# Kernel tuning notes

Hardware: AMD Instinct MI355X
Metric: run time of the kernel (lower is better)

## Reference

```python
import jax, jax.numpy as jnp
from jax import lax
import numpy as np

D_MODEL = 1024
BATCH = 8
SEQ = 4096
DEPTH = 4

HEAD_DIM = 64
N_HEADS_GROUP = 4
GROUP_WIDTH = N_HEADS_GROUP * HEAD_DIM
N_MIXERS = 4
D_MIX = N_MIXERS * GROUP_WIDTH
D_PLE = 256

RWKV_DECAY_RANK = 32
RWKV_ICL_RANK = 32
RWKV_GATE_RANK = 64
RWKV_GN_EPS = 64e-5
RWKV_WIDTHS = (GROUP_WIDTH, GROUP_WIDTH, GROUP_WIDTH, RWKV_DECAY_RANK, RWKV_ICL_RANK, RWKV_GATE_RANK)
D_IN_A = 3 * GROUP_WIDTH + RWKV_DECAY_RANK + RWKV_ICL_RANK + RWKV_GATE_RANK

GLA_KEY_DIM = 32
GLA_QK_WIDTH = N_HEADS_GROUP * GLA_KEY_DIM
GLA_GATE_RANK = 16
GLA_TAU = 16.0
GLA_CHUNK = 64
GLA_WIDTHS = (GLA_QK_WIDTH, GLA_QK_WIDTH, GROUP_WIDTH, GLA_GATE_RANK, GROUP_WIDTH)
D_IN_B = 2 * GLA_QK_WIDTH + 2 * GROUP_WIDTH + GLA_GATE_RANK

MLSTM_CONV = 4
MLSTM_CHUNK = 64
MLSTM_WIDTHS = (GROUP_WIDTH, GROUP_WIDTH, GROUP_WIDTH, GROUP_WIDTH, N_HEADS_GROUP, N_HEADS_GROUP)
D_IN_C = 4 * GROUP_WIDTH + 2 * N_HEADS_GROUP

MLA_Q_RANK = 256
MLA_KV_RANK = 128
MLA_NOPE = 64
MLA_ROPE = 32
MLA_V = HEAD_DIM
MLA_WIDTHS = (MLA_Q_RANK, MLA_KV_RANK, MLA_ROPE)
D_IN_D = MLA_Q_RANK + MLA_KV_RANK + MLA_ROPE
ROPE_THETA = 10000.0
ATTN_BLOCK = 128

D_IN = D_IN_A + D_IN_B + D_IN_C + D_IN_D

N_EXPERT_GROUPS = 4
EXPERTS_PER_GROUP = 8
N_EXPERTS = N_EXPERT_GROUPS * EXPERTS_PER_GROUP
TOP_K = 2
D_EXPERT = 512
MOE_BLOCK = 256

DN_ALPHA = (2.0 * DEPTH) ** 0.25
DN_BETA = (8.0 * DEPTH) ** -0.25
LN_EPS = 1e-5
NORM_EPS = 1e-6


def split_last(t, widths):
    return jnp.split(t, np.cumsum(widths)[:-1].tolist(), axis=-1)


def heads(t, d):
    return t.reshape(t.shape[:-1] + (t.shape[-1] // d, d))


def layer_norm(x, g, b, eps):
    xf = x.astype(jnp.float32)
    xc = xf - jnp.mean(xf, axis=-1, keepdims=True)
    y = xc * lax.rsqrt(jnp.mean(xc * xc, axis=-1, keepdims=True) + eps) * g
    if b is not None:
        y = y + b
    return y.astype(x.dtype)


def rms_norm(x, g, eps):
    xf = x.astype(jnp.float32)
    return (xf * lax.rsqrt(jnp.mean(xf * xf, axis=-1, keepdims=True) + eps) * g).astype(x.dtype)


def token_shift(x):
    return jnp.pad(x, ((0, 0), (1, 0), (0, 0)))[:, :-1]


def causal_depthwise_conv(x, w, b):
    width, ch = w.shape
    y = lax.conv_general_dilated(x, w[:, None, :].astype(x.dtype), window_strides=(1,),
                                 padding=((width - 1, 0),), dimension_numbers=('NWC', 'WIO', 'NWC'),
                                 feature_group_count=ch)
    return y + b


def rope_cos_sin(positions):
    inv_freq = ROPE_THETA ** (-jnp.arange(0, MLA_ROPE, 2, dtype=jnp.float32) / MLA_ROPE)
    ang = positions.astype(jnp.float32)[..., None] * inv_freq
    return jnp.cos(ang), jnp.sin(ang)


def apply_rope(x, cos, sin):
    x1, x2 = jnp.split(x, 2, axis=-1)
    return jnp.concatenate([x1 * cos - x2 * sin, x1 * sin + x2 * cos], axis=-1).astype(x.dtype)


def rwkv7_scan(r, w, k, v, a, b):
    bsz, _, nh, n = r.shape

    def step(state, inp):
        r_t, w_t, k_t, v_t, a_t, b_t = inp
        sa = jnp.einsum('bhvk,bhk->bhv', state, a_t)
        state = state * w_t[:, :, None, :] + sa[..., None] * b_t[:, :, None, :] + v_t[..., None] * k_t[:, :, None, :]
        return state, jnp.einsum('bhvk,bhk->bhv', state, r_t)

    seq = tuple(jnp.moveaxis(t, 1, 0) for t in (r, w, k, v, a, b))
    _, y = lax.scan(step, jnp.zeros((bsz, nh, n, n), jnp.float32), seq)
    return jnp.moveaxis(y, 0, 1)


def rwkv7_group(u, mu, w0, w_up, a0, a_up, g_up, k_k, k_a, r_k, gn_g, gn_b):
    bsz, s, _ = u.shape
    u = u + (token_shift(u) - u) * mu
    r, k, v, wd, ad, gd = split_last(u, RWKV_WIDTHS)
    log_neg_logw = -jax.nn.softplus(-(w0 + jnp.tanh(wd) @ w_up)) - 0.5
    decay = jnp.exp(-jnp.exp(log_neg_logw.astype(jnp.float32)))
    a = jax.nn.sigmoid(a0 + ad @ a_up)
    g = jax.nn.sigmoid(gd) @ g_up
    kk = heads(k * k_k, HEAD_DIM).astype(jnp.float32)
    kk = kk / jnp.maximum(jnp.sqrt(jnp.sum(kk * kk, axis=-1, keepdims=True)), 1e-12)
    k = k * (1.0 + (a - 1.0) * k_a)
    rh, kh, vh, ah = (heads(t, HEAD_DIM).astype(jnp.float32) for t in (r, k, v, a))
    y = rwkv7_scan(rh, heads(decay, HEAD_DIM), kh, vh, -kk, kk * ah)
    y = layer_norm(y, gn_g.reshape(N_HEADS_GROUP, HEAD_DIM), gn_b.reshape(N_HEADS_GROUP, HEAD_DIM), RWKV_GN_EPS)
    y = y + jnp.sum(rh * kh * r_k, axis=-1, keepdims=True) * vh
    return (y.reshape(bsz, s, GROUP_WIDTH) * g).astype(u.dtype)


def gla_chunked(q, k, v, log_a):
    bsz, s, nh, dk = q.shape
    dv = v.shape[-1]
    n = s // GLA_CHUNK

    def chunks(t):
        return jnp.moveaxis(t.astype(jnp.float32).reshape(bsz, n, GLA_CHUNK, nh, t.shape[-1]), 1, 0)

    causal = jnp.tril(jnp.ones((GLA_CHUNK, GLA_CHUNK), dtype=bool))[None, :, :, None, None]

    def step(state, inp):
        qc, kc, vc, lac = inp
        b = jnp.cumsum(lac, axis=1)
        rel = jnp.exp(jnp.where(causal, b[:, :, None] - b[:, None, :], -jnp.inf))
        scores = jnp.einsum('bihd,bjhd,bijhd->bhij', qc, kc, rel)
        o = jnp.einsum('bhij,bjhv->bihv', scores, vc) + jnp.einsum('bihd,bhdv->bihv', qc * jnp.exp(b), state)
        b_end = b[:, -1]
        state = state * jnp.exp(b_end)[..., None] + jnp.einsum('bjhd,bjhv->bhdv', kc * jnp.exp(b_end[:, None] - b), vc)
        return state, o

    _, o = lax.scan(step, jnp.zeros((bsz, nh, dk, dv), jnp.float32), (chunks(q), chunks(k), chunks(v), chunks(log_a)))
    return jnp.moveaxis(o, 0, 1).reshape(bsz, s, nh, dv)


def gla_group(u, alpha_up, alpha_b, norm_g):
    bsz, s, _ = u.shape
    q, k, v, ad, gate = split_last(u, GLA_WIDTHS)
    log_a = jax.nn.log_sigmoid((ad @ alpha_up + alpha_b).astype(jnp.float32)) / GLA_TAU
    o = gla_chunked(heads(q, GLA_KEY_DIM) * GLA_KEY_DIM ** -0.5, heads(k, GLA_KEY_DIM),
                    heads(v, HEAD_DIM), heads(log_a, GLA_KEY_DIM))
    o = rms_norm(o, norm_g.reshape(N_HEADS_GROUP, HEAD_DIM), NORM_EPS)
    return (o.reshape(bsz, s, GROUP_WIDTH) * jax.nn.silu(gate)).astype(u.dtype)


def mlstm_chunked(q, k, v, log_i, log_f):
    bsz, s, nh, d = q.shape
    c = MLSTM_CHUNK
    n = s // c

    def chunks(t):
        return jnp.moveaxis(t.reshape((bsz, n, c) + t.shape[2:]), 1, 0)

    causal = jnp.tril(jnp.ones((c, c), dtype=bool))

    def step(carry, inp):
        mem, nrm, m = carry
        qc, kc, vc, li, lf = inp
        li = jnp.swapaxes(li, 1, 2)
        f_cum = jnp.cumsum(jnp.swapaxes(lf, 1, 2), axis=-1)
        log_w = jnp.where(causal, f_cum[..., :, None] - f_cum[..., None, :] + li[..., None, :], -jnp.inf)
        log_carry = f_cum + m[..., None]
        m_row = jnp.maximum(jnp.max(log_w, axis=-1), log_carry)
        sc = jnp.einsum('bihd,bjhd->bhij', qc, kc) * jnp.exp(log_w - m_row[..., None])
        w_c = jnp.exp(log_carry - m_row)
        num = jnp.einsum('bhij,bjhd->bhid', sc, vc) + w_c[..., None] * jnp.einsum('bihd,bhde->bhie', qc, mem)
        den = jnp.sum(sc, axis=-1) + w_c * jnp.einsum('bihd,bhd->bhi', qc, nrm)
        h = num / jnp.maximum(jnp.abs(den), jnp.exp(-m_row))[..., None]
        f_end = f_cum[..., -1]
        log_kv = f_end[..., None] - f_cum + li
        m_new = jnp.maximum(f_end + m, jnp.max(log_kv, axis=-1))
        kw = jnp.exp(log_kv - m_new[..., None])
        carry_decay = jnp.exp(f_end + m - m_new)
        mem = carry_decay[..., None, None] * mem + jnp.einsum('bhj,bjhd,bjhe->bhde', kw, kc, vc)
        nrm = carry_decay[..., None] * nrm + jnp.einsum('bhj,bjhd->bhd', kw, kc)
        return (mem, nrm, m_new), jnp.swapaxes(h, 1, 2)

    init = (jnp.zeros((bsz, nh, d, d), jnp.float32), jnp.zeros((bsz, nh, d), jnp.float32),
            jnp.zeros((bsz, nh), jnp.float32))
    _, h = lax.scan(step, init, tuple(chunks(t) for t in (q, k, v, log_i, log_f)))
    return jnp.moveaxis(h, 0, 1).reshape(bsz, s, nh, d)


def mlstm_group(u, conv_w, conv_b, i_b, f_b, norm_g):
    bsz, s, _ = u.shape
    q, k, v, o, ig, fg = split_last(u, MLSTM_WIDTHS)
    qk = jax.nn.silu(causal_depthwise_conv(jnp.concatenate([q, k], axis=-1), conv_w, conv_b))
    q, k = jnp.split(qk, 2, axis=-1)
    log_i = (ig + i_b).astype(jnp.float32)
    log_f = jax.nn.log_sigmoid((fg + f_b).astype(jnp.float32))
    h = mlstm_chunked(heads(q, HEAD_DIM).astype(jnp.float32),
                      heads(k, HEAD_DIM).astype(jnp.float32) * HEAD_DIM ** -0.5,
                      heads(v, HEAD_DIM).astype(jnp.float32), log_i, log_f)
    h = layer_norm(h, norm_g.reshape(N_HEADS_GROUP, HEAD_DIM), None, LN_EPS)
    return (h.reshape(bsz, s, GROUP_WIDTH) * jax.nn.sigmoid(o)).astype(u.dtype)


def mla_group(u, cos, sin, q_norm_g, w_uq, kv_norm_g, w_ukv):
    bsz, s, _ = u.shape
    cq, ckv, kr = split_last(u, MLA_WIDTHS)
    q = heads(rms_norm(cq, q_norm_g, NORM_EPS) @ w_uq, MLA_NOPE + MLA_ROPE)
    kv = heads(rms_norm(ckv, kv_norm_g, NORM_EPS) @ w_ukv, MLA_NOPE + MLA_V)
    q_nope, q_rope = jnp.split(q, [MLA_NOPE], axis=-1)
    k_nope, v = jnp.split(kv, [MLA_NOPE], axis=-1)
# ... rest of the reference not shown
```

## Files before the change

### kernel.hip

```cpp
#ifndef CPU_TEST
#include <hip/hip_runtime.h>
#include <cstdio>
#include <cstdint>
#define HD __device__ __forceinline__
#define HDM __device__ __forceinline__
#define LANES 64
#else
#include <cmath>
#include <cstdio>
#include <cstdint>
#include <cstring>
#include <algorithm>
#define HD static inline
#define HDM inline
#define LANES 1
#endif

#define ONE_LAUNCH 1
#ifndef CFG_SMALL
constexpr int BATCH = 8, SEQ = 4096, DM = 1024, DEPTH = 4, DPLE = 256, DEXP = 512;
#else
constexpr int BATCH = 2, SEQ = 256, DM = 128, DEPTH = 2, DPLE = 32, DEXP = 128;
#endif
constexpr int T = BATCH * SEQ;
// ... 731 lines not shown
                const float rc = bf2f(uc[UA_R]), kc = bf2f(uc[UA_K]), vc = bf2f(uc[UA_V]);
                const float rp = first ? 0.f : bf2f(up[UA_R]), kp = first ? 0.f : bf2f(up[UA_K]), vp = first ? 0.f : bf2f(up[UA_V]);
                const float r = rc + (rp - rc) * mur, k = kc + (kp - kc) * muk, v = vc + (vp - vc) * muv;
                const float kkraw = k * kkc; const float ss = wave_sum(kkraw * kkraw); const float kk = kkraw / fmaxf(sqrtf(ss), 1e-12f);
                oR[o] = r; oW[o] = decay; oK[o] = k * (1.f + (a - 1.f) * kac); oV[o] = v; oA[o] = -kk; oB[o] = kk * a; } }
        __syncthreads();
    }
}
#endif

#ifndef CPU_TEST
template <int NT> __device__ __forceinline__ void ln_rows_v(const float* src, const float* g, const float* b, float* dstf, bf16_t* dstb, int lane) {
    f4v x[NT][4];
#pragma unroll
    for (int n = 0; n < NT; ++n)
#pragma unroll
        for (int i = 0; i < 4; ++i) x[n][i] = *(const f4v*)(src + (size_t)n * DM + (i * 64 + lane) * 4);
    float mean[NT], rstd[NT];
#pragma unroll
    for (int n = 0; n < NT; ++n) { float s = 0.f;
#pragma unroll
        for (int i = 0; i < 4; ++i) s += (x[n][i][0] + x[n][i][1]) + (x[n][i][2] + x[n][i][3]);
        mean[n] = wave_sum(s) * (1.f / DM); float q = 0.f;
#pragma unroll
        for (int i = 0; i < 4; ++i) { x[n][i] = x[n][i] - mean[n]; q += (x[n][i][0] * x[n][i][0] + x[n][i][1] * x[n][i][1]) + (x[n][i][2] * x[n][i][2] + x[n][i][3] * x[n][i][3]); }
        rstd[n] = 1.f / sqrtf(wave_sum(q) * (1.f / DM) + LN_EPS); }
#pragma unroll
    for (int i = 0; i < 4; ++i) { const int c = (i * 64 + lane) * 4; const f4v gv = *(const f4v*)(g + c), bv = *(const f4v*)(b + c);
#pragma unroll
        for (int n = 0; n < NT; ++n) { const f4v y = x[n][i] * rstd[n] * gv + bv; *(f4v*)(dstf + (size_t)n * DM + c) = y;
            *(unsigned long long*)(dstb + (size_t)n * DM + c) = (unsigned long long)pk2(y[0], y[1]) | ((unsigned long long)pk2(y[2], y[3]) << 32); } }
}
__device__ __forceinline__ void stage_ln2_v(CtxRef C, int l, int gw, int ngw, int lane) {
    const float* src = WSP(float, WS_X); float* dst = (l == DEPTH - 1) ? C.out : WSP(float, WS_X); bf16_t* xb = WSP(bf16_t, WS_XB);
    const float* g = INF(I_LN2G) + l * DM; const float* b = INF(I_LN2B) + l * DM;
    for (int t = gw * 2; t < T; t += ngw * 2) ln_rows_v<2>(src + (size_t)t * DM, g, b, dst + (size_t)t * DM, xb + (size_t)t * DM, lane);
}
__device__ __forceinline__ float row_sum16(float v) { v += dpp_f(v, 0); v += dpp_f(v, 1); v += dpp_f(v, 2); v += dpp_f(v, 3); return v; }
__device__ __forceinline__ void stage_post_v(CtxRef C, int l, int gw, int ngw, int lane) {
    const bf16_t* u = WSP(bf16_t, WS_U); bf16_t* mix = WSP(bf16_t, WS_MIX);
    const float* YA = WSP(float, WS_YA); const float* YB = WSP(float, WS_YB); const float* YC = WSP(float, WS_YC); const float* DEN = WSP(float, WS_DEN);
    const float* BON = WSP(float, WS_RW_BON); const bf16_t* VS = WSP(bf16_t, WS_RW_VS); const bf16_t* GG = WSP(bf16_t, WS_RW_GG);
    const int h = lane >> 4, c = lane * 4;
    const f4v gng = *(const f4v*)(INF(I_GNG) + l * GW + c), gnb = *(const f4v*)(INF(I_GNB) + l * GW + c), glag = *(const f4v*)(INF(I_GLA_G) + l * GW + c), mlng = *(const f4v*)(INF(I_MLN_G) + l * GW + c);
#pragma unroll 2
    for (int t = gw; t < T; t += ngw) {
        const size_t o = (size_t)t * GW + c;
        const f4v ya = *(const f4v*)(YA + o), yb = *(const f4v*)(YB + o), yc = *(const f4v*)(YC + o);
        const unsigned long long wg = *(const unsigned long long*)(GG + o), wv = *(const unsigned long long*)(VS + o);
        const unsigned long long wgate = *(const unsigned long long*)(u + (size_t)t * DINP + UB_G + c), wo = *(const unsigned long long*)(u + (size_t)t * DINP + UC_O + c);
        const float bon = BON[(size_t)t * 4 + h], den = DEN[(size_t)t * 4 + h];
#define UNP4(w_, a_) const float a_[4] = {__builtin_bit_cast(float, (unsigned)(w_) << 16), __builtin_bit_cast(float, (unsigned)(w_) & 0xffff0000u), __builtin_bit_cast(float, (unsigned)((w_) >> 32) << 16), __builtin_bit_cast(float, (unsigned)((w_) >> 32) & 0xffff0000u)}
        UNP4(wg, g4); UNP4(wv, v4); UNP4(wgate, gate4); UNP4(wo, o4);
#undef UNP4
        float oa[4], ob[4], oc[4];
        {   const float mean = row_sum16((ya[0] + ya[1]) + (ya[2] + ya[3])) * (1.f / 64.f); const f4v d = ya - mean;
            const float rstd = 1.f / sqrtf(row_sum16((d[0] * d[0] + d[1] * d[1]) + (d[2] * d[2] + d[3] * d[3])) * (1.f / 64.f) + RWKV_GN_EPS);
#pragma unroll
            for (int j = 0; j < 4; ++j) oa[j] = (d[j] * rstd * gng[j] + gnb[j] + bon * v4[j]) * g4[j]; }
        {   const float rstd = 1.f / sqrtf(row_sum16((yb[0] * yb[0] + yb[1] * yb[1]) + (yb[2] * yb[2] + yb[3] * yb[3])) * (1.f / 64.f) + NORM_EPS);
#pragma unroll
            for (int j = 0; j < 4; ++j) ob[j] = yb[j] * rstd * glag[j] * siluf_(gate4[j]); }
        {   const float dinv = 1.f / fmaxf(fabsf(den), 1.f); const f4v y = yc * dinv;
            const float mean = row_sum16((y[0] + y[1]) + (y[2] + y[3])) * (1.f / 64.f); const f4v d = y - mean;
            const float rstd = 1.f / sqrtf(row_sum16((d[0] * d[0] + d[1] * d[1]) + (d[2] * d[2] + d[3] * d[3])) * (1.f / 64.f) + LN_EPS);
#pragma unroll
            for (int j = 0; j < 4; ++j) oc[j] = d[j] * rstd * mlng[j] * sigmoidf_(o4[j]); }
        bf16_t* m = mix + (size_t)t * DMIX + c;
        *(unsigned long long*)m = (unsigned long long)pk2(oa[0], oa[1]) | ((unsigned long long)pk2(oa[2], oa[3]) << 32);
        *(unsigned long long*)(m + 256) = (unsigned long long)pk2(ob[0], ob[1]) | ((unsigned long long)pk2(ob[2], ob[3]) << 32);
        *(unsigned long long*)(m + 512) = (unsigned long long)pk2(oc[0], oc[1]) | ((unsigned long long)pk2(oc[2], oc[3]) << 32);
    }
}
__device__ __forceinline__ void stage_gather_v(CtxRef C, int l, int gw, int ngw, int lane) {
    const unsigned* cnt = WSP(unsigned, WS_CTL) + CW_CNT + l * NEXP * 64;
    const int* list = WSP(int, WS_LIST); const int* tokinfo = WSP(int, WS_TOKINFO);
    const bf16_t* xb = WSP(bf16_t, WS_XB); bf16_t* xg = WSP(bf16_t, WS_XG); int* rowinfo = WSP(int, WS_ROWINFO); float* rowgate = WSP(float, WS_ROWGATE);
    int e, be, ce; const int total = moe_lookup(cnt, 0, e, be, ce);
    for (int r0 = gw * 64; r0 < total; r0 += ngw * 64) {
        moe_lookup(cnt, r0, e, be, ce);
        const int slot = r0 - be + lane; int ent = -1; float gate = 0.f;
        if (slot < ce) { ent = list[(size_t)e * T + slot]; gate = ((const float*)tokinfo)[(size_t)(ent >> 1) * 4 + 2 + (ent & 1)]; }
        rowinfo[r0 + lane] = ent; rowgate[r0 + lane] = gate;
#pragma unroll 4
        for (int r = 0; r < 64; ++r) { const int en = __builtin_amdgcn_readlane(ent, r); bf16_t* d = xg + (size_t)(r0 + r) * DM + lane * 8;
            if (en >= 0) { const bf16_t* s = xb + (size_t)(en >> 1) * DM + lane * 8; const u4v a = *(const u4v*)s, b2 = *(const u4v*)(s + 512); *(u4v*)d = a; *(u4v*)(d + 512) = b2; }
            else { const u4v z = {0u, 0u, 0u, 0u}; *(u4v*)d = z; *(u4v*)(d + 512) = z; } }
    }
}
__device__ __forceinline__ void ln1_router_coop(CtxRef C, int l, __attribute__((address_space(3))) unsigned char* lds) {
    int tid = threadIdx.x; asm volatile("" : "+v"(tid));
    const int lane = tid & 63, w = __builtin_amdgcn_readfirstlane(tid >> 6);
    float* X1 = C.out; bf16_t* xb = WSP(bf16_t, WS_XB);
    const float* g = INF(I_LN1G) + l * DM; const float* b = INF(I_LN1B) + l * DM;
    const float* wrg = INF(I_WRG) + (size_t)l * DM * NGRP; const float* brg = INF(I_BRG) + l * NGRP;
    const float* wre = INF(I_WRE) + (size_t)l * DM * NEXP; const float* bre = INF(I_BRE) + l * NEXP;
    unsigned* cnt = WSP(unsigned, WS_CTL) + CW_CNT + l * NEXP * 64;
    int* tokinfo = WSP(int, WS_TOKINFO); int* list = WSP(int, WS_LIST);
    __attribute__((address_space(3))) float* part = (__attribute__((address_space(3))) float*)lds;
    for (int tb0 = blockIdx.x * 128; tb0 < T; tb0 += gridDim.x * 128) {
        for (int i = 0; i < 16; i += 2) { const int t = tb0 + w * 16 + i;
            ln_rows_v<2>(X1 + (size_t)t * DM, g, b, X1 + (size_t)t * DM, xb + (size_t)t * DM, lane); }
        asm volatile("s_waitcnt vmcnt(0)" ::: "memory");
        __syncthreads();
        for (int half = 0; half < 2; ++half) {
            const int t = tb0 + half * 64 + lane;
            float acc[36];
#pragma unroll
            for (int j = 0; j < 36; ++j) acc[j] = 0.f;
            const float* xr = X1 + (size_t)t * DM + 128 * w;
#pragma unroll 1
            for (int k4 = 0; k4 < 32; ++k4) {
                const f4v x = *(const f4v*)(xr + 4 * k4);
#pragma unroll
                for (int kk = 0; kk < 4; ++kk) { const int k = 128 * w + 4 * k4 + kk;
                    typedef __attribute__((address_space(4))) const float cfl; cfl* we = (cfl*)(wre + (size_t)k * NEXP); cfl* wg = (cfl*)(wrg + (size_t)k * NGRP);
#pragma unroll
                    for (int j = 0; j < 4; ++j) acc[j] += x[kk] * wg[j];
#pragma unroll
                    for (int j = 0; j < 32; ++j) acc[4 + j] += x[kk] * we[j]; } }
#pragma unroll
            for (int j = 0; j < 36; ++j) part[(w * 36 + j) * 64 + lane] = acc[j];
            __syncthreads();
            if (w == 0) {
                float lg[NGRP], le[NEXP];
#pragma unroll
                for (int j = 0; j < NGRP; ++j) { float s = brg[j];
#pragma unroll
                    for (int ww = 0; ww < 8; ++ww) s += part[(ww * 36 + j) * 64 + lane]; lg[j] = s; }
#pragma unroll
                for (int j = 0; j < NEXP; ++j) { float s = bre[j];
#pragma unroll
                    for (int ww = 0; ww < 8; ++ww) s += part[(ww * 36 + 4 + j) * 64 + lane]; le[j] = s; }
                int gi = 0; float gm = lg[0];
#pragma unroll
                for (int j = 1; j < NGRP; ++j) if (lg[j] > gm) { gm = lg[j]; gi = j; }
                float gs = 0.f;
#pragma unroll
                for (int j = 0; j < NGRP; ++j) gs += expf(lg[j] - gm);
                const float group_p = 1.f / gs;
                float el[EPG];
#pragma unroll
                for (int j = 0; j < EPG; ++j) { float v = le[j];
#pragma unroll
                    for (int g2 = 1; g2 < NGRP; ++g2) v = (gi == g2) ? le[g2 * EPG + j] : v;
                    el[j] = v; }
                int e0 = 0; float m0 = el[0];
#pragma unroll
                for (int j = 1; j < EPG; ++j) if (el[j] > m0) { m0 = el[j]; e0 = j; }
                int e1 = -1; float m1 = -3.0e38f;
#pragma unroll
                for (int j = 0; j < EPG; ++j) if (j != e0 && el[j] > m1) { m1 = el[j]; e1 = j; }
                const float p1 = expf(m1 - m0); const float g0 = group_p / (1.f + p1), g1 = group_p * p1 / (1.f + p1);
                const int E0 = gi * EPG + e0, E1 = gi * EPG + e1;
                tokinfo[(size_t)t * 4 + 0] = E0; tokinfo[(size_t)t * 4 + 1] = E1;
                ((float*)tokinfo)[(size_t)t * 4 + 2] = g0; ((float*)tokinfo)[(size_t)t * 4 + 3] = g1;
                const unsigned s0 = atomicAdd(cnt + E0 * 64, 1u); list[(size_t)E0 * T + s0] = t * 2 + 0;
                const unsigned s1 = atomicAdd(cnt + E1 * 64, 1u); list[(size_t)E1 * T + s1] = t * 2 + 1;
            }
            __syncthreads();
        }
    }
}
#endif

#ifndef CPU_TEST
namespace pg8 {
#define PG8_LAS __attribute__((address_space(3)))
typedef short bf16x8 __attribute__((ext_vector_type(8)));
typedef float f32x4 __attribute__((ext_vector_type(4)));
constexpr int BM = 256, BK = 64, HALF = 128, HTB = HALF * BK * 2, STAGE_BYTES = 8 * HTB;
__device__ __forceinline__ int lds_byte(int r, int c) { const int st = (r >> 4) * 2 + (c >> 5), rr = r & 15, cc = c & 31, ob = rr * 64 + cc * 2; return st * 1024 + (ob ^ (((ob >> 9) & 1) << 5)); }
__device__ __forceinline__ void stage_rc(int b, int& R, int& C) { const int st = b / 1024, sb = b % 1024, swz = sb ^ (((sb >> 9) & 1) << 5); R = (st >> 1) * 16 + swz / 64; C = (st & 1) * 32 + (swz % 64) / 2; }
__device__ __forceinline__ int perm32(int rho) { const int n = rho >> 4, i = rho & 15; return 8 * (i >> 2) + 4 * n + (i & 3); }
struct Unit { int pm, pn; long aoff, boff; };
struct Gemm { const bf16_t* A; const bf16_t* Bt; int lda, ldb, K; };

template <class F> __device__ __forceinline__ void run_epi(const F& f, const f32x4 (&acc)[2][2][4][2], const Unit& u, int wr, int wc, int fr, int fq) {
#pragma unroll
    for (int ai = 0; ai < 2; ++ai)
#pragma unroll
        for (int m = 0; m < 4; ++m) { const int row = u.pm * BM + ai * HALF + wr * 64 + m * 16 + fr;
            if constexpr (F::MODE == 1) { const int hcol = u.pn * 128 + wc * 32 + 8 * fq; float g[8], up[8];
#pragma unroll
                for (int j = 0; j < 4; ++j) { g[j] = acc[ai][0][m][0][j]; g[4 + j] = acc[ai][0][m][1][j]; up[j] = acc[ai][1][m][0][j]; up[4 + j] = acc[ai][1][m][1][j]; }
                f.put8gu(row, hcol, g, up); }
            else if constexpr (F::PERM) {
#pragma unroll
                for (int bj = 0; bj < 2; ++bj) { const int col = u.pn * BM + bj * HALF + wc * 32 + 8 * fq; float a[8];
#pragma unroll
                    for (int j = 0; j < 4; ++j) { a[j] = acc[ai][bj][m][0][j]; a[4 + j] = acc[ai][bj][m][1][j]; }
                    f.put8(row, col, a); } }
            else {
#pragma unroll
                for (int bj = 0; bj < 2; ++bj)
#pragma unroll
                    for (int n = 0; n < 2; ++n) { const int col = u.pn * BM + bj * HALF + wc * 32 + 16 * n + 4 * fq; float a[4];
#pragma unroll
                        for (int j = 0; j < 4; ++j) a[j] = acc[ai][bj][m][n][j];
                        f.put4(row, col, a); } }
        }
}

template <class Epi, class Sched>
__device__ __forceinline__ void gemm_phase(PG8_LAS unsigned char* lds, const Gemm g, const Sched& S, const Epi& E) {
    int tid = threadIdx.x; asm volatile("" : "+v"(tid));
    const int wid = __builtin_amdgcn_readfirstlane(tid >> 6), lane = tid & 63, wr = wid >> 2, wc = wid & 3, fr = lane & 15, fq = lane >> 4;
    const int K = g.K, nt = K / BK;
    unsigned voffA[2], voffB[2];
#pragma unroll
    for (int i = 0; i < 2; ++i) { int R, C; stage_rc(tid * 16 + i * 8192, R, C); const int Rb = Epi::PERM ? ((R & ~31) + perm32(R & 31)) : R;
        voffA[i] = (unsigned)(R * g.lda + C) * 2u; voffB[i] = (unsigned)(Rb * g.ldb + C) * 2u; }
    const size_t kstep = (size_t)(BK * 2);
    const size_t hstepA = (size_t)HALF * g.lda * 2, hstepB = (size_t)HALF * g.ldb * 2;
    const unsigned ldsw = (unsigned)wid * 1024u;
    const int aoff = lds_byte(wr * 64 + fr, fq * 8), boff = lds_byte(wc * 32 + fr, fq * 8);
#define PG8_SA(b, h) (((b) * 2 + (h)) * HTB)
#define PG8_SB(b, h) ((4 + (b) * 2 + (h)) * HTB)
#define PG8_STAGE(bufoff, gbase, voff) do { _Pragma("unroll") for (int _i = 0; _i < 2; ++_i) \
        __builtin_amdgcn_global_load_lds((const unsigned*)((const char*)(gbase) + (voff)[_i]), (PG8_LAS unsigned*)(lds + (bufoff) + ldsw + _i * 8192), 16, 0, 0); } while (0)
#define PG8_LDA(dst, b, h) do { _Pragma("unroll") for (int m = 0; m < 4; ++m) _Pragma("unroll") for (int k = 0; k < 2; ++k) dst[m][k] = *(const PG8_LAS bf16x8*)(lds + PG8_SA(b, h) + aoff + m * 2048 + k * 1024); } while (0)
#define PG8_LDB(dst, b, h) do { _Pragma("unroll") for (int n = 0; n < 2; ++n) _Pragma("unroll") for (int k = 0; k < 2; ++k) dst[n][k] = *(const PG8_LAS bf16x8*)(lds + PG8_SB(b, h) + boff + n * 2048 + k * 1024); } while (0)
#define PG8_MMA(ai, bj, At, Bt) do { __builtin_amdgcn_s_setprio(1); _Pragma("unroll") for (int m = 0; m < 4; ++m) _Pragma("unroll") for (int n = 0; n < 2; ++n) _Pragma("unroll") for (int k = 0; k < 2; ++k) \
        acc[ai][bj][m][n] = __builtin_amdgcn_mfma_f32_16x16x32_bf16(Bt[n][k], At[m][k], acc[ai][bj][m][n], 0, 0, 0); __builtin_amdgcn_s_setprio(0); } while (0)
#define PG8_WAIT_V(n) asm volatile("s_waitcnt vmcnt(" #n ")" ::: "memory")
#define PG8_WAIT_L(n) asm volatile("s_waitcnt lgkmcnt(" #n ")" ::: "memory")
#define PG8_BAR __builtin_amdgcn_s_barrier()
#define PG8_SCHED __builtin_amdgcn_sched_barrier(0)
    Unit cur, nxt; int ui = 0;
    if (!S.next(0, cur)) return;
    f32x4 acc[2][2][4][2];
#pragma unroll
    for (int a = 0; a < 2; ++a)
#pragma unroll
        for (int b = 0; b < 2; ++b)
#pragma unroll
            for (int m = 0; m < 4; ++m)
#pragma unroll
                for (int n = 0; n < 2; ++n) acc[a][b][m][n] = (f32x4){0.f, 0.f, 0.f, 0.f};
    bf16x8 At[4][2], B0[2][2], B1[2][2];
    const char* cA = (const char*)g.A + cur.aoff; const char* cB = (const char*)g.Bt + cur.boff;
    PG8_STAGE(PG8_SB(0, 0), cB, voffB); PG8_STAGE(PG8_SB(0, 1), cB + hstepB, voffB); PG8_STAGE(PG8_SA(0, 0), cA, voffA); PG8_STAGE(PG8_SA(0, 1), cA + hstepA, voffA);
    if (wr == 1) PG8_BAR;
    PG8_WAIT_V(2); PG8_BAR;
    PG8_STAGE(PG8_SB(1, 0), cB + kstep, voffB); PG8_STAGE(PG8_SA(1, 0), cA + kstep, voffA); PG8_STAGE(PG8_SB(1, 1), cB + hstepB + kstep, voffB);
    PG8_WAIT_V(6); PG8_BAR;
    for (;;) {
        const bool has_next = S.next(ui + 1, nxt);
        const char* nA = has_next ? (const char*)g.A + nxt.aoff : cA; const char* nB = has_next ? (const char*)g.Bt + nxt.boff : cB;
_Pragma("unroll 1")
        for (int t = 0; t < nt; t += 2) {
            const bool last = (t == nt - 2);
            const char* a1 = cA + (size_t)(t + 1) * kstep;
            const char* a2 = last ? nA : cA + (size_t)(t + 2) * kstep; const char* b2 = last ? nB : cB + (size_t)(t + 2) * kstep;
            const char* a3 = a2 + kstep; const char* b3 = b2 + kstep;
            PG8_LDB(B0, 0, 0); PG8_LDB(B1, 0, 1); PG8_SCHED; PG8_LDA(At, 0, 0); PG8_STAGE(PG8_SA(1, 1), a1 + hstepA, voffA);
            PG8_WAIT_V(8); PG8_WAIT_L(0); PG8_BAR; PG8_MMA(0, 0, At, B0); PG8_MMA(0, 1, At, B1); PG8_BAR; PG8_SCHED;
            PG8_LDA(At, 0, 1); PG8_STAGE(PG8_SB(0, 0), b2, voffB); PG8_STAGE(PG8_SB(0, 1), b2 + hstepB, voffB); PG8_STAGE(PG8_SA(0, 0), a2, voffA);
            PG8_WAIT_V(8); PG8_WAIT_L(0); PG8_BAR; PG8_MMA(1, 0, At, B0); PG8_MMA(1, 1, At, B1); PG8_BAR; PG8_SCHED;
            PG8_LDB(B0, 1, 0); PG8_LDB(B1, 1, 1); PG8_SCHED; PG8_LDA(At, 1, 0); PG8_STAGE(PG8_SA(0, 1), a2 + hstepA, voffA);
            PG8_WAIT_V(8); PG8_WAIT_L(0); PG8_BAR; PG8_MMA(0, 0, At, B0); PG8_MMA(0, 1, At, B1); PG8_BAR; PG8_SCHED;
            PG8_LDA(At, 1, 1); PG8_STAGE(PG8_SB(1, 0), b3, voffB); PG8_STAGE(PG8_SB(1, 1), b3 + hstepB, voffB); PG8_STAGE(PG8_SA(1, 0), a3, voffA);
            PG8_WAIT_V(8); PG8_WAIT_L(0); PG8_BAR; PG8_MMA(1, 0, At, B0); PG8_MMA(1, 1, At, B1); PG8_BAR; PG8_SCHED;
        }
        if (wr == 0) PG8_BAR;
        run_epi(E, acc, cur, wr, wc, fr, fq);
        if (!has_next) break;
#pragma unroll
        for (int a = 0; a < 2; ++a)
#pragma unroll
            for (int b = 0; b < 2; ++b)
#pragma unroll
                for (int m = 0; m < 4; ++m)
#pragma unroll
                    for (int n = 0; n < 2; ++n) acc[a][b][m][n] = (f32x4){0.f, 0.f, 0.f, 0.f};
        cur = nxt; cA = nA; cB = nB; ++ui;
        if (wr == 1) PG8_BAR;
    }
    PG8_WAIT_V(0);
    PG8_BAR;
#undef PG8_SA
#undef PG8_SB
#undef PG8_STAGE
#undef PG8_LDA
#undef PG8_LDB
#undef PG8_MMA
#undef PG8_WAIT_V
#undef PG8_WAIT_L
#undef PG8_BAR
#undef PG8_SCHED
}
struct DenseOrder {
    int nM, nN, G, c; long astep, bstep;
    __device__ __forceinline__ bool next(int i, Unit& u) const {
        const long L = (long)i * G + c; if (L >= (long)nM * nN) return false;
        const int w = (int)L; const int nig = 8 * nN, gid = w / nig, fm = gid * 8, gsz = (nM - fm) < 8 ? (nM - fm) : 8;
        u.pm = fm + ((w % nig) % gsz); u.pn = (w % nig) / gsz; u.aoff = (long)u.pm * astep; u.boff = (long)u.pn * bstep; return true; }
};
struct MoeOrder {
    const PG8_LAS int* tbl; int nM, nN, G, c; long astep, bstep, estep;
    __device__ __forceinline__ bool next(int i, Unit& u) const {
        const long L = (long)i * G + c; if (L >= (long)nM * nN) return false;
        const int w = (int)L; u.pm = w / nN; u.pn = w % nN; const int e = tbl[u.pm];
        u.aoff = (long)u.pm * astep; u.boff = (long)e * estep + (long)u.pn * bstep; return true; }
};
}
#endif

#ifndef CPU_TEST
namespace att {
typedef short bf16x8 __attribute__((ext_vector_type(8)));
typedef short s16x4 __attribute__((ext_vector_type(4)));
typedef float f32x16 __attribute__((ext_vector_type(16)));
typedef float f32x2_t __attribute__((ext_vector_type(2))); typedef __bf16 bf16x2_t __attribute__((ext_vector_type(2)));
typedef unsigned u32x4 __attribute__((ext_vector_type(4)));
typedef unsigned u32x2 __attribute__((ext_vector_type(2)));
#define ATT_LAS __attribute__((address_space(3)))
#define BAR_LDS() asm volatile("s_waitcnt lgkmcnt(0)\n\ts_barrier" ::: "memory")
constexpr int KP = 104, VP = 68;
constexpr int KBUF = 64 * KP * 2, VBUF = 64 * VP * 2;
constexpr int LDS_NEED = 2 * KBUF + 2 * VBUF;
__device__ __forceinline__ unsigned cvtpk(float lo, float hi) { f32x2_t v = {lo, hi}; bf16x2_t b = __builtin_convertvector(v, bf16x2_t); return __builtin_bit_cast(unsigned, b); }
__device__ __forceinline__ int crow(int r, int hi) { return (r & 3) + 8 * (r >> 2) + 4 * hi; }
__device__ __forceinline__ u32x4 scale8(const u32x4& w, float s) { u32x4 o;
#pragma unroll
    for (int j = 0; j < 4; ++j) o[j] = cvtpk(__builtin_bit_cast(float, w[j] << 16) * s, __builtin_bit_cast(float, w[j] & 0xffff0000u) * s);
    return o; }
__device__ __forceinline__ void unit(ATT_LAS unsigned char* lds, const bf16_t* Q, const bf16_t* K, const bf16_t* V, const float* rstd, bf16_t* mix, int b, int h, int qb) {
    int tid = threadIdx.x; asm volatile("" : "+v"(tid));
    const int lane = tid & 63, w = __builtin_amdgcn_readfirstlane(tid >> 6), r32 = lane & 31, hi = lane >> 5;
    const size_t tb = (size_t)b * SEQ;
    const int q = qb * 256 + w * 32 + r32;
    bf16x8 qr[6];
    { const bf16_t* qrow = Q + (tb + q) * 384 + h * 96 + 8 * hi;
#pragma unroll
      for (int ks = 0; ks < 6; ++ks) qr[ks] = *(const bf16x8*)(qrow + 16 * ks); }
    f32x16 o0, o1;
#pragma unroll
    for (int r = 0; r < 16; ++r) { o0[r] = 0.f; o1[r] = 0.f; }
    float lsum = 0.f;
    const int NT = 4 * (qb + 1);
    const int kr0 = tid / 12, kp0 = tid % 12, kr1 = (tid + 512) / 12, kp1 = (tid + 512) % 12; const bool has1 = tid < 256;
    const int vk = tid >> 3, vp = tid & 7;
    const bf16_t* gK0 = K + (tb + kr0) * 384 + h * 96 + kp0 * 8; const bf16_t* gK1 = has1 ? K + (tb + kr1) * 384 + h * 96 + kp1 * 8 : gK0;
    const bf16_t* gV = V + (tb + vk) * 256 + h * 64 + vp * 8;
    struct StageSet { u32x4 k0, k1, v; };
    StageSet SA, SB; SA.k1 = (u32x4){0u, 0u, 0u, 0u}; SB.k1 = SA.k1;
#define ATT_LOAD(S, tile) do { const size_t adv = (size_t)(tile) * 64; S.k0 = *(const u32x4*)(gK0 + adv * 384); S.k1 = *(const u32x4*)(gK1 + adv * 384); S.v = *(const u32x4*)(gV + adv * 256); } while (0)
#define ATT_WRITE(S, buf) do { \
        *(ATT_LAS u32x4*)(lds + (buf) * KBUF + (kr0 * KP + kp0 * 8) * 2) = S.k0; \
        if (has1) *(ATT_LAS u32x4*)(lds + (buf) * KBUF + (kr1 * KP + kp1 * 8) * 2) = S.k1; \
        ATT_LAS unsigned short* vt_ = (ATT_LAS unsigned short*)(lds + 2 * KBUF + (buf) * VBUF); \
        _Pragma("unroll") for (int j = 0; j < 4; ++j) { vt_[(8 * vp + 2 * j) * VP + vk] = (unsigned short)(S.v[j] & 0xffffu); vt_[(8 * vp + 2 * j + 1) * VP + vk] = (unsigned short)(S.v[j] >> 16); } } while (0)
    ATT_LOAD(SA, 0); ATT_WRITE(SA, 0); ATT_LOAD(SB, 1); ATT_LOAD(SA, 2);
    BAR_LDS();
    float mref = 0.f;
    f32x16 negm;
#pragma unroll
    for (int r = 0; r < 16; ++r) negm[r] = 0.f;
#define ATT_STEP(t, SW) do { const int buf = (t) & 1; \
          \
        bf16x8 kf0[6], kf1[6]; \
        { ATT_LAS const unsigned char* kb = lds + buf * KBUF + (r32 * KP + 8 * hi) * 2; \
// ... 624 lines not shown

__global__ void __launch_bounds__(NWAVES * 64, 2) mega(Args args) {
    extern __shared__ __attribute__((aligned(16))) unsigned char lds_raw[];
    LAS unsigned char* lds = (LAS unsigned char*)lds_raw;
    const int G = gridDim.x, bx = blockIdx.x;
    const int ngw = G * NWAVES;
    volatile LAS unsigned* MISC = (volatile LAS unsigned*)(lds + MISC_OFF);
    for (int i = threadIdx.x; i < (LDS_BYTES - RING_BYTES) / 4; i += NWAVES * 64) ((LAS unsigned*)(lds + RING_BYTES))[i] = 0u;
    __syncthreads();
    XcdBarrier bar = xcd_barrier_post((unsigned*)(args.C.ws + WS_CTL) + CW_BAR, MISC + 8);
    LAS int* tbl = (LAS int*)(lds + RING_BYTES + 1024);
    const int lo = args.ph_lo, hi = args.ph_hi;

    for (int l = 0; l < DEPTH; ++l) {
        const int p0 = l * PH_PER_LAYER;
#ifndef PHASE_MASK
#define PHASE_MASK 0x1FFF
#endif
#define IN(k) (((PHASE_MASK >> (k)) & 1) && lo <= p0 + (k) && p0 + (k) < hi)
#define LAUNDER() const __attribute__((address_space(4))) Args* ap_ = (const __attribute__((address_space(4))) Args*)__builtin_amdgcn_kernarg_segment_ptr(); asm volatile("" : "+s"(ap_)); CtxRef C = ap_->C; \
        int bxl_ = blockIdx.x; asm volatile("" : "+s"(bxl_)); const int bx = bxl_;     \
        int tid = threadIdx.x; asm volatile("" : "+v"(tid)); const int lane = tid & 63; const int wave = __builtin_amdgcn_readfirstlane(tid >> 6); const int gw = bx * NWAVES + wave; (void)gw; (void)lane; \
        wsh_t wsh = (wsh_t)(lds + wave * 16384); (void)wsh
#define SEAM(k) do { if (p0 + (k) + 1 < hi) xcd_barrier(bar); } while (0)
        if (IN(0)) { LAUNDER(); stage_convert(C, l, gw, ngw, lane, wsh); SEAM(0); }
        if (IN(1)) { LAUNDER();
            pg8::Gemm g{WSP(bf16_t, WS_XB), WSP(bf16_t, WS_WIN), DM, DM, DM};
            pg8::DenseOrder S{T / 256, DINP / 256, G, bx, (long)256 * DM * 2, (long)256 * DM * 2};
            EpiU E{WSP(bf16_t, WS_U)};
            pg8::gemm_phase(lds, g, S, E); SEAM(1); }
        if (IN(2)) { LAUNDER();
            {   pg8::Gemm g{WSP(bf16_t, WS_U) + UD_CQ, WSP(bf16_t, WS_WUQ), DINP, 256, 256};
                pg8::DenseOrder S{T / 256, 2, G, bx, (long)256 * DINP * 2, (long)256 * 256 * 2};
                EpiQ E{WSP(float, WS_ROPE), WSP(bf16_t, WS_AQ)};
                pg8::gemm_phase(lds, g, S, E); }
            {   pg8::Gemm g{WSP(bf16_t, WS_U) + UD_CKV, WSP(bf16_t, WS_WUKV), DINP, 256, 256};
                pg8::DenseOrder S{T / 256, 2, G, bx, (long)256 * DINP * 2, (long)256 * 256 * 2};
                EpiKV E{WSP(bf16_t, WS_AK), WSP(bf16_t, WS_AV)};
                pg8::gemm_phase(lds, g, S, E); }
            __syncthreads();
            SEAM(2); }
        if (IN(3)) { LAUNDER();
            mla_token_pass(C, gw, ngw, lane);
            __syncthreads();
            lin::stage1_units<0>(lds, C, l, bx, G);
            lin::stage1_units<1>(lds, C, l, bx, G);
            for (int uu = bx; uu < BATCH * NH * (SEQ / 64); uu += G) { const int bh = uu / (SEQ / 64), ch = uu % (SEQ / 64); rw7::stage1_unit(lds, C, l, bh >> 2, bh & 3, ch); }
            SEAM(3); }
        if (IN(4)) { LAUNDER();
            if (bx < 32) rw7::stage2_run(lds, C, bx >> 2, bx & 3);
            else if (bx < 64) lin::stage2_run<0>(lds, C, (bx - 32) >> 2, (bx - 32) & 3);
            else if (bx < 96) lin::stage2_run<1>(lds, C, (bx - 64) >> 2, (bx - 64) & 3);
            else {
                LAS int* slot = (LAS int*)(lds + RING_BYTES + 512);
                unsigned* ctr = WSP(unsigned, WS_CTL) + CW_ATT + l * 64;
                constexpr int NQB = SEQ / 256, NUNIT = BATCH * NH * NQB;
                for (;;) {
                    if (tid == 0) *slot = (int)atomicAdd(ctr, 1u);
                    __syncthreads();
                    const int uidx = *slot;
                    __syncthreads();
                    if (uidx >= NUNIT) break;
                    const int qb = NQB - 1 - uidx / (BATCH * NH), bh = uidx % (BATCH * NH);
                    att::unit(lds, WSP(bf16_t, WS_AQ), WSP(bf16_t, WS_AK), WSP(bf16_t, WS_AV), WSP(float, WS_RSTD), WSP(bf16_t, WS_MIX), bh >> 2, bh & 3, qb);
                }
            }
            __syncthreads();
            convert_moe_queue(C, l, lane, wsh);
            SEAM(4); }
        if (IN(5)) { LAUNDER(); stage_post_v(C, l, gw, ngw, lane); SEAM(5); }
        if (IN(6)) { LAUNDER();
            pg8::Gemm g{WSP(bf16_t, WS_MIX), WSP(bf16_t, WS_WOUT), DMIX, DMIX, DMIX};
            pg8::DenseOrder S{T / 256, DM / 256, G, bx, (long)256 * DMIX * 2, (long)256 * DMIX * 2};
            EpiPre1 E{l == 0 ? INF(I_X) : WSP(float, WS_X), C.out};
            pg8::gemm_phase(lds, g, S, E); SEAM(6); }
        if (IN(7)) { LAUNDER(); ln1_router_coop(C, l, lds); SEAM(7); }
        if (IN(8)) { LAUNDER();
            stage_gather_v(C, l, gw, ngw, lane);
            pg8::Gemm g{WSP(bf16_t, WS_PB), WSP(bf16_t, WS_WP), DPLE, DPLE, DPLE};
            pg8::DenseOrder S{T / 256, DM / 256, G, bx, (long)256 * DPLE * 2, (long)256 * DPLE * 2};
            EpiPP E{WSP(bf16_t, WS_PP)};
            pg8::gemm_phase(lds, g, S, E); SEAM(8); }
        if (IN(9)) { LAUNDER();
            pg8::Gemm g{WSP(bf16_t, WS_XG), WSP(bf16_t, WS_WGU), DM, DM, DM};
            const int ntile = moe_fill_table(C, l, tbl, tid);
            pg8::MoeOrder S{tbl, ntile, 2 * DEXP / 256, G, bx, (long)256 * DM * 2, (long)256 * DM * 2, (long)2 * DEXP * DM * 2};
            EpiH E{WSP(bf16_t, WS_H)};
            pg8::gemm_phase(lds, g, S, E); SEAM(9); }
        if (IN(10)) { LAUNDER();
            pg8::Gemm g{WSP(bf16_t, WS_H), WSP(bf16_t, WS_WD), DEXP, DEXP, DEXP};
            const int ntile = moe_fill_table(C, l, tbl, tid);
            pg8::MoeOrder S{tbl, ntile, DM / 256, G, bx, (long)256 * DEXP * 2, (long)256 * DEXP * 2, (long)DM * DEXP * 2};
            EpiY E{WSP(int, WS_ROWINFO), WSP(float, WS_ROWGATE), WSP(bf16_t, WS_YBUF)};
            pg8::gemm_phase(lds, g, S, E); SEAM(10); }
        if (IN(11)) { LAUNDER();
            pg8::Gemm g{WSP(bf16_t, WS_XB), WSP(bf16_t, WS_WPG), DM, DM, DM};
            pg8::DenseOrder S{T / 256, DM / 256, G, bx, (long)256 * DM * 2, (long)256 * DM * 2};
            EpiPre2 E{C.out, WSP(bf16_t, WS_YBUF), WSP(bf16_t, WS_PP), INF(I_PLEBG) + l * DM, WSP(float, WS_X)};
            pg8::gemm_phase(lds, g, S, E); SEAM(11); }
        if (IN(12)) { LAUNDER(); stage_ln2_v(C, l, gw, ngw, lane); SEAM(12); }
#undef IN
#undef SEAM
    }
}

extern "C" void kernel_launch(void* const* d_in, const int* in_sizes, int n_in, void* d_out, int out_size, void* d_ws, size_t ws_size, hipStream_t stream) {
    static int grid = 0;
    if (grid == 0) {
        if (n_in != N_IN || out_size != T * DM || ws_size < WS_END) { fprintf(stderr, "kernel_launch: bad sizes n_in %d out %d ws %zu need %zu\n", n_in, out_size, ws_size, (size_t)WS_END); grid = -1; return; }
        int dev = 0, cus = 0, per_cu = 0;
        hipGetDevice(&dev); hipDeviceGetAttribute(&cus, hipDeviceAttributeMultiprocessorCount, dev);
        if (hipFuncSetAttribute((const void*)mega, hipFuncAttributeMaxDynamicSharedMemorySize, LDS_BYTES) != hipSuccess) { fprintf(stderr, "hipFuncSetAttribute failed\n"); grid = -1; return; }
        if (hipOccupancyMaxActiveBlocksPerMultiprocessor(&per_cu, (const void*)mega, NWAVES * 64, LDS_BYTES) != hipSuccess || per_cu < 1) { fprintf(stderr, "occupancy query: %d\n", per_cu); }
        (void)hipGetLastError();
        grid = cus;
    }
    if (grid < 0) return;
    hipMemsetAsync((char*)d_ws + WS_CTL, 0, CTL_BYTES, stream);
    Args a{};
    for (int i = 0; i < N_IN; ++i) a.C.in[i] = d_in[i];
    a.C.out = (float*)d_out; a.C.ws = (unsigned char*)d_ws;
#ifndef ONE_LAUNCH
    for (int ph = 0; ph < NPHASES; ++ph) { a.ph_lo = ph; a.ph_hi = ph + 1; hipLaunchKernelGGL(mega, dim3(grid), dim3(NWAVES * 64), LDS_BYTES, stream, a); }
#else
    a.ph_lo = 0; a.ph_hi = NPHASES; hipLaunchKernelGGL(mega, dim3(grid), dim3(NWAVES * 64), LDS_BYTES, stream, a);
#endif
}
#else
template <class E> static void cpu_gemm(const bf16_t* A, int lda, const bf16_t* Bt, int ldb, int K, int M, int N, const E& e, const int* base = nullptr, long estep = 0) {
    for (int row = 0; row < M; ++row) {
        const bf16_t* B = Bt;
        if (base) B = Bt + (size_t)moe_expert_of_row(base, row) * estep;
        if constexpr (E::MODE == 1) {
            for (int hc = 0; hc < N / 2; hc += 8) { float g[8], u[8];
                for (int j = 0; j < 8; ++j) { float ag = 0.f, au = 0.f; const bf16_t* bg = B + (size_t)rowmap(1, hc + j) * ldb; const bf16_t* bu = B + (size_t)rowmap(2, hc + j) * ldb;
                    for (int k = 0; k < K; ++k) { const float a = bf2f(A[(size_t)row * lda + k]); ag += a * bf2f(bg[k]); au += a * bf2f(bu[k]); } g[j] = ag; u[j] = au; }
                e.put8gu(row, hc, g, u); }
        } else if constexpr (E::PERM) {
            for (int c = 0; c < N; c += 8) { float a8[8];
                for (int j = 0; j < 8; ++j) { float acc = 0.f; for (int k = 0; k < K; ++k) acc += bf2f(A[(size_t)row * lda + k]) * bf2f(B[(size_t)(c + j) * ldb + k]); a8[j] = acc; }
                e.put8(row, c, a8); }
        } else {
            for (int c = 0; c < N; c += 4) { float a4[4];
                for (int j = 0; j < 4; ++j) { float acc = 0.f; for (int k = 0; k < K; ++k) acc += bf2f(A[(size_t)row * lda + k]) * bf2f(B[(size_t)(c + j) * ldb + k]); a4[j] = acc; }
                e.put4(row, c, a4); }
        }
    }
}
static void cpu_forward(CtxRef C) {
    static float shbuf[4096];
    for (int l = 0; l < DEPTH; ++l) {
        stage_convert(C, l, 0, 1, 0, shbuf);
        { EpiU E{WSP(bf16_t, WS_U)}; cpu_gemm(WSP(bf16_t, WS_XB), DM, WSP(bf16_t, WS_WIN), DM, DM, T, DINP, E); }
        stage_prep(C, l, 0, 1, 0, shbuf);
        for (int b = 0; b < BATCH; ++b) for (int h = 0; h < NH; ++h) {
            for (int v = 0; v < 64; ++v) { rwkv_scan_thread(C, b, h, v); gla_scan_thread(C, b, h, v); }
            for (int e = 0; e < 65; ++e) mlstm_scan_thread(C, b, h, e);
            for (int q = 0; q < SEQ; ++q) attn_thread(C, b, h, q, q); }
        stage_post(C, l, 0, 1, 0);
        { EpiPre1 E{l == 0 ? INF(I_X) : WSP(float, WS_X), C.out}; cpu_gemm(WSP(bf16_t, WS_MIX), DMIX, WSP(bf16_t, WS_WOUT), DMIX, DMIX, T, DM, E); }
        stage_ln1_router(C, l, 0, 1, 0, shbuf);
        stage_gather(C, l, 0, 1, 0);
        { EpiPP E{WSP(bf16_t, WS_PP)}; cpu_gemm(WSP(bf16_t, WS_PB), DPLE, WSP(bf16_t, WS_WP), DPLE, DPLE, T, DM, E); }
        int base[NEXP + 1]; moe_bases(C, l, base);
        { EpiH E{WSP(bf16_t, WS_H)}; cpu_gemm(WSP(bf16_t, WS_XG), DM, WSP(bf16_t, WS_WGU), DM, DM, base[NEXP], 2 * DEXP, E, base, (long)2 * DEXP * DM); }
        { EpiY E{WSP(int, WS_ROWINFO), WSP(float, WS_ROWGATE), WSP(bf16_t, WS_YBUF)}; cpu_gemm(WSP(bf16_t, WS_H), DEXP, WSP(bf16_t, WS_WD), DEXP, DEXP, base[NEXP], DM, E, base, (long)DM * DEXP); }
        { EpiPre2 E{C.out, WSP(bf16_t, WS_YBUF), WSP(bf16_t, WS_PP), INF(I_PLEBG) + l * DM, WSP(float, WS_X)}; cpu_gemm(WSP(bf16_t, WS_XB), DM, WSP(bf16_t, WS_WPG), DM, DM, T, DM, E); }
        stage_ln2(C, l, 0, 1, 0);
    }
}
#endif
// ... 1 lines not shown
```

Measured before the change: 7.107 ms.

## Fuse MoE token gather into gate/up GEMM via per-row indexed LDS staging

Drops the separate copy of routed token rows into a packed gather buffer and has the expert gate/up GEMM load A rows straight from the normalized activations, using a per-tile row-to-token table held in LDS. This removes a full write and re-read of the gathered activation matrix each layer. The cost is per-row address computation in the pipelined staging loop, and padding rows now read token 0 instead of zeros. The rowtok table is filled for at most 5 units per block, which assumes each block processes no more than 5 tiles.

```diff
diff --git a/kernel.hip b/kernel.hip
--- a/kernel.hip
+++ b/kernel.hip
@@ -837,10 +837,6 @@
         const int slot = r0 - be + lane; int ent = -1; float gate = 0.f;
         if (slot < ce) { ent = list[(size_t)e * T + slot]; gate = ((const float*)tokinfo)[(size_t)(ent >> 1) * 4 + 2 + (ent & 1)]; }
         rowinfo[r0 + lane] = ent; rowgate[r0 + lane] = gate;
-#pragma unroll 4
-        for (int r = 0; r < 64; ++r) { const int en = __builtin_amdgcn_readlane(ent, r); bf16_t* d = xg + (size_t)(r0 + r) * DM + lane * 8;
-            if (en >= 0) { const bf16_t* s = xb + (size_t)(en >> 1) * DM + lane * 8; const u4v a = *(const u4v*)s, b2 = *(const u4v*)(s + 512); *(u4v*)d = a; *(u4v*)(d + 512) = b2; }
-            else { const u4v z = {0u, 0u, 0u, 0u}; *(u4v*)d = z; *(u4v*)(d + 512) = z; } }
     }
 }
 __device__ __forceinline__ void ln1_router_coop(CtxRef C, int l, __attribute__((address_space(3))) unsigned char* lds) {
@@ -957,15 +953,21 @@
         }
 }
 
-template <class Epi, class Sched>
-__device__ __forceinline__ void gemm_phase(PG8_LAS unsigned char* lds, const Gemm g, const Sched& S, const Epi& E) {
+template <class Epi, class Sched, bool GATHER = false>
+__device__ __forceinline__ void gemm_phase(PG8_LAS unsigned char* lds, const Gemm g, const Sched& S, const Epi& E, const PG8_LAS int* rowtok = nullptr) {
     int tid = threadIdx.x; asm volatile("" : "+v"(tid));
     const int wid = __builtin_amdgcn_readfirstlane(tid >> 6), lane = tid & 63, wr = wid >> 2, wc = wid & 3, fr = lane & 15, fq = lane >> 4;
     const int K = g.K, nt = K / BK;
-    unsigned voffA[2], voffB[2];
+    unsigned voffA[2], voffB[2]; int rowA[2];
 #pragma unroll
     for (int i = 0; i < 2; ++i) { int R, C; stage_rc(tid * 16 + i * 8192, R, C); const int Rb = Epi::PERM ? ((R & ~31) + perm32(R & 31)) : R;
-        voffA[i] = (unsigned)(R * g.lda + C) * 2u; voffB[i] = (unsigned)(Rb * g.ldb + C) * 2u; }
+        voffA[i] = GATHER ? (unsigned)C * 2u : (unsigned)(R * g.lda + C) * 2u; voffB[i] = (unsigned)(Rb * g.ldb + C) * 2u; rowA[i] = R; }
+    unsigned gc[2][2], gn[2][2];
+#define PG8_GOFF(dst, uidx) do { _Pragma("unroll") for (int h_ = 0; h_ < 2; ++h_) _Pragma("unroll") for (int i_ = 0; i_ < 2; ++i_) \
+        dst[h_][i_] = (unsigned)rowtok[(uidx) * 256 + 128 * h_ + rowA[i_]] * (unsigned)(g.lda * 2) + voffA[i_]; } while (0)
+#define PG8_STAGEA(bufoff, kptr, h, NX) do { if constexpr (GATHER) { _Pragma("unroll") for (int _i = 0; _i < 2; ++_i) \
+            __builtin_amdgcn_global_load_lds((const unsigned*)((const char*)(kptr) + ((NX) ? gn[h][_i] : gc[h][_i])), (PG8_LAS unsigned*)(lds + (bufoff) + ldsw + _i * 8192), 16, 0, 0); } \
+        else PG8_STAGE(bufoff, (const char*)(kptr) + ((h) ? hstepA : 0), voffA); } while (0)
     const size_t kstep = (size_t)(BK * 2);
     const size_t hstepA = (size_t)HALF * g.lda * 2, hstepB = (size_t)HALF * g.ldb * 2;
     const unsigned ldsw = (unsigned)wid * 1024u;
@@ -995,27 +997,29 @@
                 for (int n = 0; n < 2; ++n) acc[a][b][m][n] = (f32x4){0.f, 0.f, 0.f, 0.f};
     bf16x8 At[4][2], B0[2][2], B1[2][2];
     const char* cA = (const char*)g.A + cur.aoff; const char* cB = (const char*)g.Bt + cur.boff;
-    PG8_STAGE(PG8_SB(0, 0), cB, voffB); PG8_STAGE(PG8_SB(0, 1), cB + hstepB, voffB); PG8_STAGE(PG8_SA(0, 0), cA, voffA); PG8_STAGE(PG8_SA(0, 1), cA + hstepA, voffA);
+    if constexpr (GATHER) { PG8_GOFF(gc, 0); }
+    PG8_STAGE(PG8_SB(0, 0), cB, voffB); PG8_STAGE(PG8_SB(0, 1), cB + hstepB, voffB); PG8_STAGEA(PG8_SA(0, 0), cA, 0, false); PG8_STAGEA(PG8_SA(0, 1), cA, 1, false);
     if (wr == 1) PG8_BAR;
     PG8_WAIT_V(2); PG8_BAR;
-    PG8_STAGE(PG8_SB(1, 0), cB + kstep, voffB); PG8_STAGE(PG8_SA(1, 0), cA + kstep, voffA); PG8_STAGE(PG8_SB(1, 1), cB + hstepB + kstep, voffB);
+    PG8_STAGE(PG8_SB(1, 0), cB + kstep, voffB); PG8_STAGEA(PG8_SA(1, 0), cA + kstep, 0, false); PG8_STAGE(PG8_SB(1, 1), cB + hstepB + kstep, voffB);
     PG8_WAIT_V(6); PG8_BAR;
     for (;;) {
         const bool has_next = S.next(ui + 1, nxt);
         const char* nA = has_next ? (const char*)g.A + nxt.aoff : cA; const char* nB = has_next ? (const char*)g.Bt + nxt.boff : cB;
+        if constexpr (GATHER) { if (has_next) { PG8_GOFF(gn, ui + 1); } else { _Pragma("unroll") for (int h_ = 0; h_ < 2; ++h_) _Pragma("unroll") for (int i_ = 0; i_ < 2; ++i_) gn[h_][i_] = gc[h_][i_]; } }
 _Pragma("unroll 1")
         for (int t = 0; t < nt; t += 2) {
             const bool last = (t == nt - 2);
             const char* a1 = cA + (size_t)(t + 1) * kstep;
             const char* a2 = last ? nA : cA + (size_t)(t + 2) * kstep; const char* b2 = last ? nB : cB + (size_t)(t + 2) * kstep;
             const char* a3 = a2 + kstep; const char* b3 = b2 + kstep;
-            PG8_LDB(B0, 0, 0); PG8_LDB(B1, 0, 1); PG8_SCHED; PG8_LDA(At, 0, 0); PG8_STAGE(PG8_SA(1, 1), a1 + hstepA, voffA);
+            PG8_LDB(B0, 0, 0); PG8_LDB(B1, 0, 1); PG8_SCHED; PG8_LDA(At, 0, 0); PG8_STAGEA(PG8_SA(1, 1), a1, 1, false);
             PG8_WAIT_V(8); PG8_WAIT_L(0); PG8_BAR; PG8_MMA(0, 0, At, B0); PG8_MMA(0, 1, At, B1); PG8_BAR; PG8_SCHED;
-            PG8_LDA(At, 0, 1); PG8_STAGE(PG8_SB(0, 0), b2, voffB); PG8_STAGE(PG8_SB(0, 1), b2 + hstepB, voffB); PG8_STAGE(PG8_SA(0, 0), a2, voffA);
+            PG8_LDA(At, 0, 1); PG8_STAGE(PG8_SB(0, 0), b2, voffB); PG8_STAGE(PG8_SB(0, 1), b2 + hstepB, voffB); PG8_STAGEA(PG8_SA(0, 0), a2, 0, last);
             PG8_WAIT_V(8); PG8_WAIT_L(0); PG8_BAR; PG8_MMA(1, 0, At, B0); PG8_MMA(1, 1, At, B1); PG8_BAR; PG8_SCHED;
-            PG8_LDB(B0, 1, 0); PG8_LDB(B1, 1, 1); PG8_SCHED; PG8_LDA(At, 1, 0); PG8_STAGE(PG8_SA(0, 1), a2 + hstepA, voffA);
+            PG8_LDB(B0, 1, 0); PG8_LDB(B1, 1, 1); PG8_SCHED; PG8_LDA(At, 1, 0); PG8_STAGEA(PG8_SA(0, 1), a2, 1, last);
             PG8_WAIT_V(8); PG8_WAIT_L(0); PG8_BAR; PG8_MMA(0, 0, At, B0); PG8_MMA(0, 1, At, B1); PG8_BAR; PG8_SCHED;
-            PG8_LDA(At, 1, 1); PG8_STAGE(PG8_SB(1, 0), b3, voffB); PG8_STAGE(PG8_SB(1, 1), b3 + hstepB, voffB); PG8_STAGE(PG8_SA(1, 0), a3, voffA);
+            PG8_LDA(At, 1, 1); PG8_STAGE(PG8_SB(1, 0), b3, voffB); PG8_STAGE(PG8_SB(1, 1), b3 + hstepB, voffB); PG8_STAGEA(PG8_SA(1, 0), a3, 0, last);
             PG8_WAIT_V(8); PG8_WAIT_L(0); PG8_BAR; PG8_MMA(1, 0, At, B0); PG8_MMA(1, 1, At, B1); PG8_BAR; PG8_SCHED;
         }
         if (wr == 0) PG8_BAR;
@@ -1030,10 +1034,13 @@
 #pragma unroll
                     for (int n = 0; n < 2; ++n) acc[a][b][m][n] = (f32x4){0.f, 0.f, 0.f, 0.f};
         cur = nxt; cA = nA; cB = nB; ++ui;
+        if constexpr (GATHER) { _Pragma("unroll") for (int h_ = 0; h_ < 2; ++h_) _Pragma("unroll") for (int i_ = 0; i_ < 2; ++i_) gc[h_][i_] = gn[h_][i_]; }
         if (wr == 1) PG8_BAR;
     }
     PG8_WAIT_V(0);
     PG8_BAR;
+#undef PG8_GOFF
+#undef PG8_STAGEA
 #undef PG8_SA
 #undef PG8_SB
 #undef PG8_STAGE
@@ -1824,11 +1831,15 @@
             EpiPP E{WSP(bf16_t, WS_PP)};
             pg8::gemm_phase(lds, g, S, E); SEAM(8); }
         if (IN(9)) { LAUNDER();
-            pg8::Gemm g{WSP(bf16_t, WS_XG), WSP(bf16_t, WS_WGU), DM, DM, DM};
+            pg8::Gemm g{WSP(bf16_t, WS_XB), WSP(bf16_t, WS_WGU), DM, DM, DM};
             const int ntile = moe_fill_table(C, l, tbl, tid);
-            pg8::MoeOrder S{tbl, ntile, 2 * DEXP / 256, G, bx, (long)256 * DM * 2, (long)256 * DM * 2, (long)2 * DEXP * DM * 2};
+            pg8::MoeOrder S{tbl, ntile, 2 * DEXP / 256, G, bx, 0L, (long)256 * DM * 2, (long)2 * DEXP * DM * 2};
+            LAS int* rowtok = (LAS int*)(lds + RING_BYTES + 4096);
+            { const int* rowinfo = WSP(int, WS_ROWINFO);
+              for (int i = 0; i < 5; ++i) { pg8::Unit uu_; if (!S.next(i, uu_)) break; if (tid < 256) { const int ent = rowinfo[uu_.pm * 256 + tid]; rowtok[i * 256 + tid] = ent < 0 ? 0 : (ent >> 1); } } }
+            __syncthreads();
             EpiH E{WSP(bf16_t, WS_H)};
-            pg8::gemm_phase(lds, g, S, E); SEAM(9); }
+            pg8::gemm_phase<EpiH, pg8::MoeOrder, true>(lds, g, S, E, rowtok); SEAM(9); }
         if (IN(10)) { LAUNDER();
             pg8::Gemm g{WSP(bf16_t, WS_H), WSP(bf16_t, WS_WD), DEXP, DEXP, DEXP};
             const int ntile = moe_fill_table(C, l, tbl, tid);
```

Result: faster. 6.829 ms (-3.9%).
